# Kernel tuning notes

Hardware: AMD Instinct MI355X
Metric: run time of the kernel (lower is better)

Reference implementation:

```python
import jax, jax.numpy as jnp
from jax import lax
import numpy as np

D_MODEL = 1024
BATCH = 1
SEQ = 16384
DEPTH = 4
DEC_BATCH = 32
DEC_SEQ = 32
PAST_LEN = 2048

CHUNK = 64
D_FF = 4 * D_MODEL
N_AB_LAYERS = (DEPTH + 1) // 2
N_C_LAYERS = DEPTH // 2
RET_HEADS = 4
RET_DK = D_MODEL // 16
RET_DV = D_MODEL // 8
ROPE_BASE = 10000.0
HG_HEADS = 4
HG_DK = D_MODEL // 8
HG_DV = D_MODEL // 8
AB_IN = 2 * RET_HEADS * RET_DK + 2 * RET_HEADS * RET_DV + 2 * HG_HEADS * HG_DK + 2 * HG_HEADS * HG_DV
AB_OUT = RET_HEADS * RET_DV + HG_HEADS * HG_DV
RW_N = 64
RW_HEADS = D_MODEL // RW_N
RW_DECAY_LORA = 64
RW_AAA_LORA = 64
RW_MV_LORA = 32
RW_GATE_LORA = 160
NORM_EPS = 1e-6
RW_LN_EPS = 64e-5


def _rmsnorm(x, g):
    xf = x.astype(jnp.float32)
    y = xf * lax.rsqrt(jnp.mean(xf * xf, -1, keepdims=True) + NORM_EPS)
    return (y * g.astype(jnp.float32)).astype(x.dtype)


def _head_rms(o):
    return o * lax.rsqrt(jnp.mean(o * o, -1, keepdims=True) + NORM_EPS)


def _rotary(x, pos):
    half = x.shape[-1] // 2
    inv = ROPE_BASE ** (-jnp.arange(half, dtype=jnp.float32) / half)
    ang = pos[:, None] * inv[None, :]
    cos = jnp.cos(ang)[None, :, None, :]
    sin = jnp.sin(ang)[None, :, None, :]
    x1, x2 = x[..., :half], x[..., half:]
    return jnp.concatenate([x1 * cos - x2 * sin, x1 * sin + x2 * cos], -1)


def _chunked_scan(step, s0, *seqs):
    b, t = seqs[0].shape[:2]
    l = min(t, CHUNK)
    n = t // l
    blocks = tuple(jnp.moveaxis(a.reshape((b, n, l) + a.shape[2:]), 1, 0) for a in seqs)
    s, out = lax.scan(lambda s, xs: step(s, *xs), s0, blocks)
    out = jnp.moveaxis(out, 0, 1)
    return out.reshape((b, t) + out.shape[3:]), s


def _retention_step(s, q, k, v):
    l = q.shape[1]
    log_g = jnp.log1p(-jnp.exp2(-5.0 - jnp.arange(RET_HEADS, dtype=jnp.float32)))
    idx = jnp.arange(l, dtype=jnp.float32)
    rel = idx[:, None] - idx[None, :]
    dmat = jnp.exp(jnp.where(rel[None] >= 0, rel[None] * log_g[:, None, None], -jnp.inf))
    scores = jnp.einsum('bihd,bjhd->bhij', q, k) * dmat
    inner = jnp.einsum('bhij,bjhe->bihe', scores, v)
    cross = jnp.einsum('bihd,bhde->bihe', q, s) * jnp.exp((idx[:, None] + 1.0) * log_g[None, :])[None, :, :, None]
    k_dec = k * jnp.exp((l - 1.0 - idx)[:, None] * log_g[None, :])[None, :, :, None]
    s_new = jnp.exp(l * log_g)[None, :, None, None] * s + jnp.einsum('bjhd,bjhe->bhde', k_dec, v)
    return s_new, inner + cross


def _hgrn2_step(s, q, k, v, log_f):
    l = q.shape[1]
    b = jnp.cumsum(log_f, axis=1)
    causal = jnp.tril(jnp.ones((l, l), dtype=bool))
    diff = b[:, :, None] - b[:, None, :]
    decay = jnp.exp(jnp.where(causal[None, :, :, None, None], diff, -jnp.inf))
    attn = jnp.einsum('bihc,bjhc,bijhc->bhij', q, k, decay)
    inner = jnp.einsum('bhij,bjhe->bihe', attn, v)
    cross = jnp.einsum('bihc,bhce->bihe', q * jnp.exp(b), s)
    b_last = b[:, -1:]
    s_new = jnp.exp(b_last[:, 0])[..., None] * s + jnp.einsum('bjhc,bjhe->bhce', k * jnp.exp(b_last - b), v)
    return s_new, inner + cross


def _mix_ab(h, pos, s_ret, s_hg, w_in, lb, hg_g, w_out):
    f32 = jnp.float32
    bsz, t, _ = h.shape
    z = (h @ w_in).astype(f32)
    widths = [RET_HEADS * RET_DK] * 2 + [RET_HEADS * RET_DV] * 2 + [HG_HEADS * HG_DK] * 2 + [HG_HEADS * HG_DV] * 2
    cuts = [int(c) for c in np.cumsum(widths)[:-1]]
    q_a, k_a, v_a, g_a, q_b, f_b, i_b, g_b = jnp.split(z, cuts, axis=-1)
    q = _rotary(q_a.reshape(bsz, t, RET_HEADS, RET_DK), pos) * (RET_DK ** -0.5)
    k = _rotary(k_a.reshape(bsz, t, RET_HEADS, RET_DK), pos)
    v = v_a.reshape(bsz, t, RET_HEADS, RET_DV)
    o_a, s_ret = _chunked_scan(_retention_step, s_ret.astype(f32), q, k, v)
    o_a = _head_rms(o_a).reshape(bsz, t, -1) * jax.nn.silu(g_a)
    lb = lb.reshape(HG_HEADS, HG_DK)
    zf = f_b.reshape(bsz, t, HG_HEADS, HG_DK)
    log_f = jnp.logaddexp(jnp.log(lb), jnp.log1p(-lb) + jax.nn.log_sigmoid(zf))
    k_b = (1.0 - lb) * jax.nn.sigmoid(-zf)
    q_h = jax.nn.silu(q_b).reshape(bsz, t, HG_HEADS, HG_DK)
    v_h = i_b.reshape(bsz, t, HG_HEADS, HG_DV)
    o_b, s_hg = _chunked_scan(_hgrn2_step, s_hg.astype(f32), q_h, k_b, v_h, log_f)
    o_b = (_head_rms(o_b) * hg_g.astype(f32)).reshape(bsz, t, -1) * jax.nn.sigmoid(g_b)
    out = jnp.concatenate([o_a, o_b], -1).astype(h.dtype) @ w_out
    return out, s_ret, s_hg


def _mix_rwkv(h, shift, s_wkv, v_first, vres, mu, w_rkv, w0, w1, w2, a0, a1, a2, g1, g2, k_k, k_a, r_k, ln_g, ln_b, w_out):
    f32 = jnp.float32
    bsz, t, d = h.shape
    prev = jnp.concatenate([shift[:, None].astype(h.dtype), h[:, :-1]], axis=1)
    xx = prev - h
    xr, xw, xk, xv, xa, xg = [h + xx * mu[i] for i in range(6)]
    r = (xr @ w_rkv[0]).astype(f32)
    k = (xk @ w_rkv[1]).astype(f32)
    v = (xv @ w_rkv[2]).astype(f32)
    if vres is None:
        v_first = v
    else:
        v0, v1, v2 = vres
        v = v + (v_first - v) * jax.nn.sigmoid((v0 + (xv @ v1) @ v2).astype(f32))
    w = -jax.nn.softplus(-(w0 + jnp.tanh(xw @ w1) @ w2).astype(f32)) - 0.5
    decay = jnp.exp(-jnp.exp(w))
    a = jax.nn.sigmoid((a0 + (xa @ a1) @ a2).astype(f32))
    g = jax.nn.sigmoid(xg @ g1) @ g2
    heads = lambda u: u.reshape(bsz, t, RW_HEADS, RW_N)
    kk = heads(k * k_k)
    kk = kk / jnp.maximum(jnp.sqrt(jnp.sum(kk * kk, -1, keepdims=True)), 1e-12)
    k_h = heads(k * (1.0 + (a - 1.0) * k_a))
    r_h, v_h, w_h, a_h = heads(r), heads(v), heads(decay), heads(a)

    def step(s, inp):
        r_t, w_t, k_t, v_t, kk_t, a_t = inp
        sa = jnp.einsum('bhij,bhj->bhi', s, -kk_t)
        s = s * w_t[:, :, None, :] + sa[..., None] * (kk_t * a_t)[:, :, None, :] + v_t[..., None] * k_t[:, :, None, :]
        return s, jnp.einsum('bhij,bhj->bhi', s, r_t)

    tm = lambda u: jnp.moveaxis(u, 1, 0)
    s_wkv, y = lax.scan(step, s_wkv.astype(f32), tuple(tm(u) for u in (r_h, w_h, k_h, v_h, kk, a_h)))
    y = tm(y)
    mean = jnp.mean(y, -1, keepdims=True)
    var = jnp.mean(jnp.square(y - mean), -1, keepdims=True)
    y = ((y - mean) * lax.rsqrt(var + RW_LN_EPS)).reshape(bsz, t, d) * ln_g + ln_b
    y = y + (jnp.sum(r_h * k_h * r_k, -1, keepdims=True) * v_h).reshape(bsz, t, d)
    out = (y * g).astype(h.dtype) @ w_out
    return out, s_wkv, h[:, -1], v_first


def _trunk(x, c, pos, s_ret, s_hg, s_wkv, s_shift, W):
    lb_all = jnp.cumsum(jax.nn.softmax(W['hg_lb'].astype(jnp.float32), axis=0), axis=0)
    lb_all = lb_all - lb_all[:1]
    cond = jax.nn.silu(c)
    new_ret, new_hg, new_wkv, new_shift = [], [], [], []
    v_first = None
    for layer in range(DEPTH):
        mod = cond @ W['mod_w'][layer] + W['mod_b'][layer]
        sh1, sc1, gt1, sh2, sc2, gt2 = [u[:, None] for u in jnp.split(mod, 6, axis=-1)]
        hmix = _rmsnorm(x, W['norm_mix_g'][layer]) * (1.0 + sc1) + sh1
        m = layer // 2
        if layer % 2 == 0:
            out, r_s, h_s = _mix_ab(hmix, pos, s_ret[m], s_hg[m], W['ab_w_in'][m], lb_all[m], W['hg_norm_g'][m], W['ab_w_out'][m])
            new_ret.append(r_s)
            new_hg.append(h_s)
        else:
            vres = None if m == 0 else (W['rw_v0'][m - 1], W['rw_v1'][m - 1], W['rw_v2'][m - 1])
            out, w_s, sh_s, v_first = _mix_rwkv(hmix, s_shift[m], s_wkv[m], v_first, vres, W['rw_mu'][m], W['rw_w_rkv'][m], W['rw_w0'][m], W['rw_w1'][m], W['rw_w2'][m], W['rw_a0'][m], W['rw_a1'][m], W['rw_a2'][m], W['rw_g1'][m], W['rw_g2'][m], W['rw_k_k'][m], W['rw_k_a'][m], W['rw_r_k'][m], W['rw_ln_g'][m], W['rw_ln_b'][m], W['rw_w_out'][m])
            new_wkv.append(w_s)
            new_shift.append(sh_s)
        x = x + gt1 * out
        hmlp = _rmsnorm(x, W['norm_mlp_g'][layer]) * (1.0 + sc2) + sh2
        x = x + gt2 * (jnp.square(jax.nn.relu(hmlp @ W['mlp_w1'][layer])) @ W['mlp_w2'][layer])
    y = _rmsnorm(x, W['final_g'])
    return (y, jnp.stack(new_ret).astype(s_ret.dtype), jnp.stack(new_hg).astype(s_hg.dtype),
            jnp.stack(new_wkv).astype(s_wkv.dtype), jnp.stack(new_shift).astype(s_shift.dtype))


def setup_inputs(seed: int = 0) -> dict:
    key = jax.random.key(seed)
    ks = iter(jax.random.split(key, 64))
    f32 = jnp.float32

    def nrm(shape, scale):
        return scale * jax.random.normal(next(ks), shape, f32)

    def uni(shape, lo, hi):
        return jax.random.uniform(next(ks), shape, f32, lo, hi)

    d = D_MODEL
    return {
        'x_prompt': nrm((BATCH, SEQ, d), 1.0),
        'x_sample': nrm((DEC_BATCH, DEC_SEQ, d), 1.0),
        'state_ret': nrm((N_AB_LAYERS, DEC_BATCH, RET_HEADS, RET_DK, RET_DV), 0.5),
        'state_hgrn': nrm((N_AB_LAYERS, DEC_BATCH, HG_HEADS, HG_DK, HG_DV), 0.5),
        'state_wkv': nrm((N_C_LAYERS, DEC_BATCH, RW_HEADS, RW_N, RW_N), 0.3),
        'state_shift': nrm((N_C_LAYERS, DEC_BATCH, d), 1.0),
        'c_prompt': nrm((BATCH, d), 1.0),
        'c_sample': nrm((DEC_BATCH, d), 1.0),
        'mod_w': nrm((DEPTH, d, 6 * d), 0.5 * d ** -0.5),
        'mod_b': nrm((DEPTH, 6 * d), 0.02),
        'norm_mix_g': 1.0 + nrm((DEPTH, d), 0.05),
        'norm_mlp_g': 1.0 + nrm((DEPTH, d), 0.05),
        'final_g': 1.0 + nrm((d,), 0.05),
        'mlp_w1': nrm((DEPTH, d, D_FF), d ** -0.5),
        'mlp_w2': nrm((DEPTH, D_FF, d), D_FF ** -0.5),
        'ab_w_in': nrm((N_AB_LAYERS, d, AB_IN), d ** -0.5),
# ... rest of the reference not shown
```

## Files before the change

kernel.hip:

```cpp
#include <hip/hip_runtime.h>
#include <cstdio>
#include <cstdint>

#define LAS __attribute__((address_space(3)))
#define GAS __attribute__((address_space(1)))
typedef unsigned short bf16_t;
typedef short bf16x8 __attribute__((ext_vector_type(8)));
typedef float f32x4 __attribute__((ext_vector_type(4)));
typedef float f32x2 __attribute__((ext_vector_type(2)));
typedef unsigned u32x4 __attribute__((ext_vector_type(4)));
typedef unsigned u32x2 __attribute__((ext_vector_type(2)));

#ifndef LOCAL_SKIP
#define LOCAL_SKIP 0
#endif
constexpr int D = 1024, MP = 16384, MS = 1024, M = MP + MS, NSEQ = 33, DFF = 4096, ABIN = 3584;
constexpr int NCHUNK = 288;
constexpr int SLOT_E = 4 * 8192 + 4 * 16384;
constexpr float NORM_EPS = 1e-6f, RW_LN_EPS = 64e-5f;

constexpr size_t MiB = 1u << 20;
constexpr size_t WS_CTL = 0, WS_MOD = 1 * MiB, ZERO_BYTES = 65536;
constexpr size_t WS_ROPE = 5 * MiB;
constexpr size_t WS_ARENA = 10 * MiB;
// ... 431 lines not shown
        for (int it = gw; it < NI; it += NGW) { int r = it;
            if (r < I_1) { transpose_item(w1, DFF, (bf16_t*)(ar + AR_W1), D, 0, 0, nullptr, 0, scr, r, lane); continue; } r -= I_1;
            if (r < I_2) { transpose_item(w2, D, (bf16_t*)(ar + AR_W2), DFF, 0, 0, nullptr, 0, scr, r, lane); continue; } r -= I_2;
            if (r < 3 * I_P) { const int p = r / I_P;
                transpose_item(wrkv + (size_t)p * D * D, D, wc1, 2048, p * D, 0, nullptr, 0, scr, r % I_P, lane); continue; } r -= 3 * I_P;
            transpose_item(wo, D, (bf16_t*)(ar + AR_WO), D, 0, 0, nullptr, 0, scr, r, lane); }
        const int gt = F.vcu * NT + tid, NG = F.G * NT;
        const float* lw1 = F.in[I_RW1] + (size_t)m * D * 64; const float* la1 = F.in[I_RA1] + (size_t)m * D * 64; const float* lv1 = F.in[I_RV1]; const float* lg1 = F.in[I_RG1] + (size_t)m * D * 160;
        for (int idx = gt; idx < 512 * 2048; idx += NG) { const int n = idx >> 11, k = idx & 2047, kk = k & 1023, nn = n & 255;
            const float* src = nullptr; int ns = 0, mi = 0, nc = 0;
            if (n < 256) { if (nn < 64) { src = lw1; ns = 64; mi = 1; nc = nn; } else if (nn < 128) { src = la1; ns = 64; mi = 4; nc = nn - 64; } else if (nn < 160 && m == 1) { src = lv1; ns = 32; mi = 3; nc = nn - 128; } }
            else if (nn < 160) { src = lg1; ns = 160; mi = 5; nc = nn; }
            float v = 0.f; if (src) { const float muv = mu[mi * D + kk]; v = src[(size_t)kk * ns + nc] * (k < 1024 ? 1.f - muv : muv); }
            wc1[(size_t)(3072 + n) * 2048 + k] = (bf16_t)f2bf(v); }
        bf16_t* wc2 = (bf16_t*)(ar + AR_WC2);
        const float* lw2 = F.in[I_RW2] + (size_t)m * 64 * D; const float* la2 = F.in[I_RA2] + (size_t)m * 64 * D; const float* lv2 = F.in[I_RV2]; const float* lg2 = F.in[I_RG2] + (size_t)m * 160 * D;
        for (int idx = gt; idx < 4096 * 256; idx += NG) { const int k = idx >> 12, n = idx & 4095, g = n >> 10, nn = n & 1023;
            const float* src = (g == 0) ? lw2 : (g == 1) ? la2 : (g == 2) ? lv2 : lg2; const int ks = (g == 0 || g == 1) ? 64 : (g == 2 ? 32 : 160);
            float v = 0.f; if (k < ks && !(g == 2 && m == 0)) v = src[(size_t)k * D + nn];
            wc2[(size_t)n * 256 + k] = (bf16_t)f2bf(v); }
    }
}

__device__ __forceinline__ void mod_phase(Frame& F) {
    const int tid = otid(); const int lane = tid & 63;
    const float* __restrict__ SC = (const float*)(F.ws + WS_MOD + 3584 * 1024);
    float* MOD = (float*)(F.ws + WS_MOD);
    LAS float* red = (LAS float*)F.lds;
    for (int task = F.vcu; task < 4 * 96; task += F.G) { const int l = task / 96, n = (task % 96) * 64 + lane, ks = F.wave;
        const float* w = F.in[I_MODW] + ((size_t)l * D + ks * 128) * 6144 + n;
        float acc[NSEQ];
#pragma unroll
        for (int s = 0; s < NSEQ; ++s) acc[s] = 0.f;
        for (int k = 0; k < 128; k += 4) { const float w0 = w[(size_t)k * 6144], w1 = w[(size_t)(k + 1) * 6144], w2 = w[(size_t)(k + 2) * 6144], w3 = w[(size_t)(k + 3) * 6144];
#pragma unroll
            for (int s = 0; s < NSEQ; ++s) { const f32x4 c4 = *(const f32x4*)(SC + s * D + ks * 128 + k); acc[s] += (c4[0] * w0 + c4[1] * w1) + (c4[2] * w2 + c4[3] * w3); } }
        __syncthreads();
#pragma unroll
        for (int s = 0; s < NSEQ; ++s) red[(F.wave * NSEQ + s) * 64 + lane] = acc[s];
        __syncthreads();
        for (int i = tid; i < NSEQ * 64; i += NT) { const int s = i >> 6, c = i & 63; float t = F.in[I_MODB][l * 6144 + (task % 96) * 64 + c];
#pragma unroll
            for (int q = 0; q < 8; ++q) t += red[(q * NSEQ + s) * 64 + c];
            MOD[((size_t)l * NSEQ + s) * 6144 + (task % 96) * 64 + c] = t; }
    }
    __syncthreads();
}

__device__ __forceinline__ void prologue(Frame& F) {
    const int tid = otid(); const int lane = tid & 63; (void)lane;
    const int gt = F.vcu * NT + tid, NG = F.G * NT;
    { f32x2* tab = (f32x2*)(F.ws + WS_ROPE);
// ... 70 lines not shown
                for (int j = 0; j < 4; ++j) v[j] = *(const LAS f32x4*)(xs + rr * 1024 + 4 * lane + 256 * j);
                norm_row<MODE>(F, layer, r, v, MOD, gvec, lane, ho);
                if (rr == 0) {
#pragma unroll
                    for (int j = 0; j < 4; ++j) hp[j] = *((const f32x4*)(F.in[I_SSHIFT] + ((size_t)m * 32 + sq) * D) + lane + 64 * j);
                } else { f32x4 pv[4];
#pragma unroll
                    for (int j = 0; j < 4; ++j) pv[j] = *(const LAS f32x4*)(xs + (rr - 1) * 1024 + 4 * lane + 256 * j);
                    hmix_calc(mp, gvec, pv, lane, hp); }
                write_mixes(F, m, r, ho, hp, lane); }
            __syncthreads(); }
    } else if constexpr (PEND > 0) {
        __syncthreads();
#pragma unroll
        for (int q = 0; q < 2; ++q) { const int idx = tid + q * NT, rr = idx >> 8, c4 = (idx & 255) * 4; const int r = r0s + rr; if (4 * F.vcu + rr < MS) {
                const int pn = c4 >> 8; const float* pb = (const float*)(F.ws + WS_PART) + ((size_t)((((r >> 8) - 64) * 4 + pn) * PEND) << 16) + (r & 255) * 256 + (c4 & 255);
                f32x4 acc = (f32x4){0.f, 0.f, 0.f, 0.f};
#pragma unroll
                for (int ks = 0; ks < PEND; ++ks) acc += *(const f32x4*)(pb + ((size_t)ks << 16));
                const f32x4 g4 = *(const f32x4*)(gmod + (size_t)seq_of_row(r) * 6144 + c4); f32x4 x4 = FIRSTS ? *(const f32x4*)(F.in[I_XS] + (size_t)(r - MP) * D + c4) : *(const f32x4*)(F.out + (size_t)r * D + c4);
                x4 = x4 + g4 * acc; *(f32x4*)(F.out + (size_t)r * D + c4) = x4; *(LAS f32x4*)(xs + rr * 1024 + c4) = x4; } }
        __syncthreads();
    }
    for (int r = gw; r < MP; r += NGW) {
        const f32x4* xr = (const f32x4*)((FIRSTP ? F.in[I_XP] : F.out) + (size_t)r * D) + lane; f32x4 v[4], ho[4];
#pragma unroll
        for (int j = 0; j < 4; ++j) v[j] = xr[64 * j];
        if constexpr (MODE == 1) { f32x4 pv[4], hp[4];
#pragma unroll
            for (int j = 0; j < 4; ++j) pv[j] = (r > 0) ? *((const f32x4*)(F.out + (size_t)(r - 1) * D) + lane + 64 * j) : (f32x4){0.f, 0.f, 0.f, 0.f};
            norm_row<MODE>(F, layer, r, v, MOD, gvec, lane, ho);
            if (r > 0) hmix_calc(MOD, gvec, pv, lane, hp); else {
#pragma unroll
                for (int j = 0; j < 4; ++j) hp[j] = (f32x4){0.f, 0.f, 0.f, 0.f}; }
            write_mixes(F, m, r, ho, hp, lane);
        } else norm_row<MODE>(F, layer, r, v, MOD, gvec, lane, ho);
    }
    if constexpr (MODE != 1) {
        if (F.wave < 4 && 4 * F.vcu + F.wave < MS) { const int r = r0s + F.wave; f32x4 v[4], ho[4];
#pragma unroll
            for (int j = 0; j < 4; ++j) { if constexpr (PEND > 0) v[j] = *(const LAS f32x4*)(xs + F.wave * 1024 + 4 * lane + 256 * j); else v[j] = *((const f32x4*)(FIRSTS ? F.in[I_XS] + (size_t)(r - MP) * D : F.out + (size_t)r * D) + lane + 64 * j); }
            norm_row<MODE>(F, layer, r, v, MOD, gvec, lane, ho); } }
}

template <int MT, int NTT> __device__ __forceinline__ void wave_mm_nt(f32x4 (&acc)[MT][NTT], const LAS bf16_t* X, int ldx, const LAS bf16_t* Y, int ldy, int K, int fr, int fq) {
    for (int k0 = 0; k0 < K; k0 += 32) {
        bf16x8 xa[MT], yb[NTT];
// ... 169 lines not shown
            for (int u = 0; u < 8; ++u) { const unsigned pw = pk2(s0, s1); if constexpr (DRY) asm volatile("" :: "v"(pw)); else ST32[(size_t)(c0 + u) * NP + gt] = pw; s0 = d0[u] * s0 + bflo(kv[u]); s1 = d1[u] * s1 + bfhi(kv[u]); }
        }
        float* outp = hg ? F.out + O_HGP + (size_t)m * 65536 + head * 16384 : F.out + O_RETP + (size_t)m * 32768 + head * 8192;
        outp[(size_t)cch * 128 + e] = s0; outp[(size_t)(cch + 1) * 128 + e] = s1;
    } else {
        const int NG2 = F.G * NT - NP; if (NG2 <= 0) return;
        for (int idx = gt - NP; idx < 32 * NP; idx += NG2) { const int b = idx / NP, pr = idx % NP;
            const int eo = 2 * pr; const bool hg = eo >= 32768; const int eo2 = hg ? eo - 32768 : eo; const int head = hg ? eo2 >> 14 : eo2 >> 13; const int cch = hg ? (eo2 & 127) : (eo2 & 63); const int e = hg ? ((eo2 & 16383) >> 7) : ((eo2 & 8191) >> 6);
            float d0, d1; if (hg) { const f32x2 dd = *(const f32x2*)(DEC + ((size_t)(256 + b) * 4 + head) * 128 + cch); d0 = dd.x; d1 = dd.y; } else { d0 = d1 = __expf(32.f * log1pf(-exp2f(-5.f - (float)head))); }
            const size_t so = hg ? ((size_t)(m * 32 + b) * 4 + head) * 16384 : ((size_t)(m * 32 + b) * 4 + head) * 8192;
            const float* sin_ = (hg ? F.in[I_SHG] : F.in[I_SRET]) + so; float* sout = F.out + (hg ? O_HGS : O_RETS) + so;
            const float i0 = sin_[(size_t)cch * 128 + e], i1 = sin_[(size_t)(cch + 1) * 128 + e];
            const unsigned kv = ST32[(size_t)(256 + b) * NP + pr]; if constexpr (!DRY) ST32[(size_t)(256 + b) * NP + pr] = pk2(i0, i1);
            sout[(size_t)cch * 128 + e] = d0 * i0 + bflo(kv); sout[(size_t)(cch + 1) * 128 + e] = d1 * i1 + bfhi(kv); }
    }
}

constexpr int RL_AT = 0, RL_RT = 9216, RL_BT = 18432, RL_KT = 27648, RL_BHT = 36864, RL_KHT = 46080, RL_VT = 55296, RL_AAB = 64512, RL_AAK = 81920, RL_ARB = 91136, RL_ARK = 100352,
              RL_U0T = 109568, RL_VEC = 118784, RL_PSUM = 119808;
constexpr int RL_G = RL_AAB, RL_WW = RL_BT, RL_APT = RL_AAK;
constexpr int RL_PL = RL_AT, RL_RL = RL_BT, RL_Y0L = RL_BT + 4608, RL_QTL = RL_AAB, RL_S = RL_BHT;
__device__ __forceinline__ int pperm(int k) { return 32 * (k >> 5) + 8 * ((k >> 2) & 3) + 4 * ((k >> 4) & 1) + (k & 3); }

template <bool DRY = false> __device__ __forceinline__ void rwkv_out_epilogue(Frame& F, int m, const f32x4 (&y)[4], size_t row, int h, int fq) {
    bf16_t* RKV = (bf16_t*)(F.ws + WS_RKV); const bf16_t* GG = (const bf16_t*)(F.ws + WS_G); const float* BON = (const float*)(F.ws + WS_BON);
    float s1 = 0.f;
#pragma unroll
    for (int nt = 0; nt < 4; ++nt) s1 += (y[nt][0] + y[nt][1]) + (y[nt][2] + y[nt][3]);
    s1 += __shfl_xor(s1, 16); s1 += __shfl_xor(s1, 32);
    const float mean = s1 * (1.f / 64.f); float s2 = 0.f;
#pragma unroll
    for (int nt = 0; nt < 4; ++nt)
#pragma unroll
        for (int r = 0; r < 4; ++r) { const float d = y[nt][r] - mean; s2 += d * d; }
    s2 += __shfl_xor(s2, 16); s2 += __shfl_xor(s2, 32);
    const float rstd = 1.f / sqrtf(s2 * (1.f / 64.f) + RW_LN_EPS), bon = BON[row * 16 + h];
#pragma unroll
    for (int nt = 0; nt < 4; ++nt) { const int i = h * 64 + 16 * nt + 4 * fq;
        const f32x4 lg = *(const f32x4*)(F.in[I_RLNG] + m * D + i), lb = *(const f32x4*)(F.in[I_RLNB] + m * D + i);
        const u32x2 vv = *(const u32x2*)(RKV + row * 3072 + 2048 + i), gg = *(const u32x2*)(GG + row * D + i);
        const float v4[4] = {bflo(vv.x), bfhi(vv.x), bflo(vv.y), bfhi(vv.y)}, g4[4] = {bflo(gg.x), bfhi(gg.x), bflo(gg.y), bfhi(gg.y)}; float o[4];
#pragma unroll
        for (int r = 0; r < 4; ++r) o[r] = ((y[nt][r] - mean) * rstd * lg[r] + lb[r] + bon * v4[r]) * g4[r];
        u32x2 w; w.x = pk2(o[0], o[1]); w.y = pk2(o[2], o[3]); if constexpr (DRY) asm volatile("" :: "v"(w.x), "v"(w.y)); else *(u32x2*)(RKV + row * 3072 + i) = w; }
}

template <int S, int L> struct SubstQ {
    static constexpr int RQ = L / 4, NV4 = RQ / 4;
    static __device__ __forceinline__ void run(float (&x)[RQ], f32x4 (&aq)[3][NV4], const LAS float* ap) {
        if constexpr (S < L - 1) {
            if constexpr (S + 2 < L - 1) {
#pragma unroll
                for (int k = 0; k < NV4; ++k) aq[(S + 2) % 3][k] = *(const LAS f32x4*)(ap + (S + 2) * 68 + 4 * k);
            }
            constexpr int own = S / RQ, ctrl = own * 0x55;
            const float xs = __builtin_bit_cast(float, __builtin_amdgcn_update_dpp(0, __builtin_bit_cast(int, x[S % RQ]), ctrl, 0xf, 0xf, false));
#pragma unroll
            for (int k = 0; k < NV4; ++k) { x[4 * k] += aq[S % 3][k][0] * xs; x[4 * k + 1] += aq[S % 3][k][1] * xs; x[4 * k + 2] += aq[S % 3][k][2] * xs; x[4 * k + 3] += aq[S % 3][k][3] * xs;
                asm volatile("" : "+v"(x[4 * k]), "+v"(x[4 * k + 1]), "+v"(x[4 * k + 2]), "+v"(x[4 * k + 3])); }
            asm volatile("" ::: "memory");
            SubstQ<S + 1, L>::run(x, aq, ap);
        }
    }
};
struct RawRegs { u32x4 r, k, v, w, a; };
__device__ __forceinline__ void rwkv_load_raw(Frame& F, int u, int tid, RawRegs& raw) {
    const int c = u >> 4, h = u & 15; int r0, pos0; chunk_geom(c, r0, pos0); const int L = c < 256 ? 64 : 32; int t = tid >> 3; t = t < L ? t : 0;
// ... 128 lines not shown
              *(LAS u32x2*)(RLs + (it * 16 + fr) * 72 + n0) = p; *(LAS f32x4*)(Y0L + (it * 16 + fr) * 68 + n0) = y0[0][q]; }
          const int sb = c - 256; const float* sin_ = F.in[I_SWKV] + (((size_t)m * 32 + sb) * 16 + h) * 4096; float* sout = F.out + O_WKVS + (((size_t)m * 32 + sb) * 16 + h) * 4096;
          for (int it2 = tid; it2 < 64 * 16; it2 += NT) { const int i = it2 >> 4, j4 = (it2 & 15) * 4; const f32x4 sv = *(const f32x4*)(sin_ + i * 64 + j4); u32x2 p; p.x = pk2(sv[0], sv[1]); p.y = pk2(sv[2], sv[3]); *(LAS u32x2*)(Sl + i * 72 + j4) = p; }
          __syncthreads();
          if (w < 2) { f32x4 y[1][4];
#pragma unroll
              for (int q = 0; q < 4; ++q) y[0][q] = *(const LAS f32x4*)(Y0L + (w * 16 + fr) * 68 + q * 16 + 4 * fq);
              wave_mm_nt<1, 4>(y, RLs + w * 16 * 72, 72, Sl, 72, 64, fr, fq);
              rwkv_out_epilogue<DRY>(F, m, y[0], (size_t)(r0 + w * 16 + fr), h, fq); }
          else if (w < 6) { const int mi = w - 2; f32x4 tl[1][4];
#pragma unroll
              for (int q = 0; q < 4; ++q) { const int j = q * 16 + 4 * fq; const f32x4 sv = *(const f32x4*)(sin_ + (mi * 16 + fr) * 64 + j), gl4 = *(const LAS f32x4*)(GLV + j), qv = *(const LAS f32x4*)(QTL + (mi * 16 + fr) * 68 + j);
                  tl[0][q] = (f32x4){__expf(gl4[0]) * sv[0] + qv[0], __expf(gl4[1]) * sv[1] + qv[1], __expf(gl4[2]) * sv[2] + qv[2], __expf(gl4[3]) * sv[3] + qv[3]}; }
              wave_mm_nt<1, 4>(tl, Sl + mi * 16 * 72, 72, PL, 72, 64, fr, fq);
#pragma unroll
              for (int q = 0; q < 4; ++q) *(f32x4*)(sout + (mi * 16 + fr) * 64 + q * 16 + 4 * fq) = tl[0][q]; }
      }
    }
}

constexpr int SC_GRP = 4, SC_CH = 8192 + 2048 + 256, SC_LCH = 9216 + 2304 + 256, SC_LBUF = SC_GRP * SC_LCH;
template <int SKIP = 0> __device__ __forceinline__ void rwkv_scan_phase(Frame& F, int layer) {
    const int tid = otid(); const int lane = tid & 63, m = layer >> 1; const int b = blockIdx.x;
    if (b >= 64) return;
    const int h = 2 * (b & 7) + (b >> 5), sl = (b >> 3) & 3;
    const unsigned char* REC = F.ws + WS_REC;
    constexpr int NG = 256 / SC_GRP, DEPTH = 4;
    static_assert(NG % DEPTH == 0, "scan groups vs prefetch depth");
    if (F.wave != 0) {
        constexpr int NV = SC_GRP * SC_CH / 16, NLT = NT - 64, NPT = (NV + NLT - 1) / NLT;
        struct RegSet { u32x4 v[NPT]; };
        RegSet sets[DEPTH];
        unsigned poff[NPT], pdst[NPT];
#pragma unroll
        for (int q = 0; q < NPT; ++q) { int v = (tid - 64) + q * NLT; v = v < NV ? v : NV - 1; const int cc = v / (SC_CH / 16), o = (v % (SC_CH / 16)) * 16;
            poff[q] = (unsigned)(cc * REC_B + o + (o >= 10240 ? 6144 : (o >= 8192 ? sl * 2048 : 0)));
            const int lo = (o < 8192) ? (o >> 7) * 144 + (o & 127) : (o < 10240) ? 9216 + ((o - 8192) >> 7) * 144 + ((o - 8192) & 127) : 9216 + 2304 + (o - 10240);
            pdst[q] = (unsigned)(cc * SC_LCH + lo); }
        auto issue = [&](int g, RegSet& st) { const unsigned char* gb = REC + ((size_t)h * 256 + g * SC_GRP) * REC_B;
#pragma unroll
            for (int q = 0; q < NPT; ++q) st.v[q] = *(const u32x4*)(gb + poff[q]); };
        auto commit = [&](int buf, const RegSet& st) {
#pragma unroll
            for (int q = 0; q < NPT; ++q) *(LAS u32x4*)(F.lds + buf * SC_LBUF + pdst[q]) = st.v[q]; };
        if (!(SKIP & 2)) {
#pragma unroll
            for (int d = 0; d < DEPTH; ++d) issue(d, sets[d]);
// ... 36 lines not shown
                            for (int s = 0; s < 2; ++s) pn[mm][s] = *(const LAS bf16x8*)(cb + SC_LCH + pfo + mm * 2304 + s * 64); }
                    bf16x8 Tf[2];
#pragma unroll
                    for (int mm = 0; mm < 4; ++mm) { u32x2 p; p.x = pk2(T[mm][0], T[mm][1]); p.y = pk2(T[mm][2], T[mm][3]); *(u32x2*)(tdst + 16 * mm + 4 * q4) = p;
                        Tf[mm >> 1][(mm & 1) * 4 + 0] = (short)(p.x & 0xffffu); Tf[mm >> 1][(mm & 1) * 4 + 1] = (short)(p.x >> 16); Tf[mm >> 1][(mm & 1) * 4 + 2] = (short)(p.y & 0xffffu); Tf[mm >> 1][(mm & 1) * 4 + 3] = (short)(p.y >> 16); }
#pragma unroll
                    for (int mm = 0; mm < 4; ++mm) {
                        f32x4 acc = (f32x4){gv[mm][0] * T[mm][0] + bflo(qv[mm].x), gv[mm][1] * T[mm][1] + bfhi(qv[mm].x), gv[mm][2] * T[mm][2] + bflo(qv[mm].y), gv[mm][3] * T[mm][3] + bfhi(qv[mm].y)};
                        acc = __builtin_amdgcn_mfma_f32_16x16x32_bf16(pf[mm][0], Tf[0], acc, 0, 0, 0); acc = __builtin_amdgcn_mfma_f32_16x16x32_bf16(pf[mm][1], Tf[1], acc, 0, 0, 0);
                        T[mm] = acc; }
                    if (cc + 1 < SC_GRP) {
#pragma unroll
                        for (int mm = 0; mm < 4; ++mm) { pf[mm][0] = pn[mm][0]; pf[mm][1] = pn[mm][1]; } }
                }
            }
            __syncthreads();
        }
        float* outp = F.out + O_WKVP + ((size_t)m * 16 + h) * 4096 + (size_t)i * 64;
#pragma unroll
        for (int mm = 0; mm < 4; ++mm) *(f32x4*)(outp + 16 * mm + 4 * q4) = T[mm];
    }
}

template <bool DRY = false> __device__ __forceinline__ void rwkv_output_phase(Frame& F, int layer) {
    const int tid = otid(); const int lane = tid & 63, fr = lane & 15, fq = lane >> 4, m = layer >> 1;
    const bf16_t* RKV = (const bf16_t*)(F.ws + WS_RKV); const bf16_t* TST = (const bf16_t*)(F.ws + WS_TST);
    const int gw = F.vcu * NWAVES + F.wave, NGW = F.G * NWAVES;
    for (int u = gw; u < 256 * 16 * 4; u += NGW) { const int it = u & 3, h = (u >> 2) & 15, c = u >> 6;
        const size_t row = (size_t)(64 * c + 16 * it + fr); const bf16_t* ts = TST + ((size_t)h * 256 + c) * 4096;
        f32x4 y[4];
#pragma unroll
        for (int nt = 0; nt < 4; ++nt) { const u32x2 yv = *(const u32x2*)(RKV + row * 3072 + h * 64 + 16 * nt + 4 * fq); y[nt] = (f32x4){bflo(yv.x), bfhi(yv.x), bflo(yv.y), bfhi(yv.y)}; }
#pragma unroll
        for (int s = 0; s < 2; ++s) { const bf16x8 xa = *(const bf16x8*)(RKV + row * 3072 + 1024 + h * 64 + 32 * s + 8 * fq);
#pragma unroll
            for (int nt = 0; nt < 4; ++nt) { const bf16x8 yb = *(const bf16x8*)(ts + (16 * nt + fr) * 64 + 32 * s + 8 * fq); y[nt] = __builtin_amdgcn_mfma_f32_16x16x32_bf16(yb, xa, y[nt], 0, 0, 0); } }
        rwkv_out_epilogue<DRY>(F, m, y, row, h, fq);
    }
}

#define GRID_BAR() xcd_barrier(bar)
#ifndef PHASE_MASK
#define PHASE_MASK 0xffffffffu
#endif
#define PH(k) if (PHASE_MASK & (1u << (k)))
#ifndef REP_MASK
#define REP_MASK 0u
#endif
#define REP(k) (((REP_MASK) >> (k)) & 1u)
#ifndef LOCAL_SKIP
#define LOCAL_SKIP 0
#endif
#ifndef EXTRA_BARS
#define EXTRA_BARS 0
#endif
template <int layer> __device__ __forceinline__ void layer_body(Frame& F, const XcdBarrier& bar) {
    unsigned char* ws = F.ws; unsigned char* ar = ws + WS_ARENA;
    bf16_t* XN = (bf16_t*)(ws + WS_XN);
    const float* MOD = (const float*)(ws + WS_MOD);
    constexpr int m = layer >> 1; const float* modl = MOD + (size_t)layer * NSEQ * 6144;
    PH(1) for (int rep = 0; rep <= (int)REP(1); ++rep) if (layer > 0) convert_layer_weights(F, layer);
    if constexpr ((layer & 1) == 0) {
        PH(2) for (int rep = 0; rep <= (int)REP(2); ++rep) { if constexpr (layer == 0) norm_pass<0, 0, true, true>(F, layer); else norm_pass<0, 8>(F, layer, layer - 1, 5120); }
        GRID_BAR();
        PH(3) { using GC = pg8::Geo<D, D, D, 30, 0, 1 << 20, 0>; pg8::Gemm<GC> g{XN, (const bf16_t*)(ar + AR_WIN), nullptr}; pg8::StaticOrder S; S.init(M, ABIN, F.G, (int)blockIdx.x);
          pg8::EpiBf16<0> E{(bf16_t*)(ws + WS_Z), ABIN};
          pg8::gemm_phase<pg8::EpiBf16<0>, pg8::StaticOrder, GC, true, true>(F.lds, g, S, E);
          if (REP(3)) { pg8::EpiNull<true> EN; pg8::gemm_phase<pg8::EpiNull<true>, pg8::StaticOrder, GC, true, true>(F.lds, g, S, EN); } }
        GRID_BAR();
        PH(4) for (int rep = 0; rep <= (int)REP(4); ++rep) for (int u = F.vcu; u < NCHUNK * 8; u += F.G) { const int c = u >> 3, hh = (u + u / F.G) & 7;
            if (c < 256) { if (hh < 4) ab_summary_unit<64, false>(F, layer, c, hh); else ab_summary_unit<64, true>(F, layer, c, hh - 4); }
            else { if (hh < 4) ab_summary_unit<32, false>(F, layer, c, hh); else ab_summary_unit<32, true>(F, layer, c, hh - 4); } }
        GRID_BAR();
        PH(5) { if (REP(5)) ab_scan<true>(F, layer); ab_scan<false>(F, layer); }
        GRID_BAR();
        PH(6) for (int rep = 0; rep <= (int)REP(6); ++rep) for (int u = F.vcu; u < NCHUNK * 8; u += F.G) { const int c = u >> 3, hh = (u + u / F.G) & 7;
            if (c < 256) { if (hh < 4) ab_output_unit<64, false>(F, layer, c, hh); else ab_output_unit<64, true>(F, layer, c, hh - 4); }
            else { if (hh < 4) ab_output_unit<32, false>(F, layer, c, hh); else ab_output_unit<32, true>(F, layer, c, hh - 4); } }
        GRID_BAR();
        PH(7) { using GC = pg8::Geo<D, D, D, 30, 0, 1 << 20, 0>; pg8::Gemm<GC> g{XN, (const bf16_t*)(ar + AR_WOUT), nullptr}; pg8::StaticOrder S; S.init(MP, D, F.G, (int)blockIdx.x);
          pg8::EpiRes E{F.out, modl, 2048, (layer == 0) ? F.in[I_XP] : F.out};
          pg8::gemm_phase<pg8::EpiRes, pg8::StaticOrder, GC, true, true>(F.lds, g, S, E);
          if (REP(7)) { pg8::EpiNull<false> EN; pg8::gemm_phase<pg8::EpiNull<false>, pg8::StaticOrder, GC, true, true>(F.lds, g, S, EN); }
          using GC2 = pg8::Geo<D, D, 256, 30, 0, 1 << 20, 0, true>; pg8::Gemm<GC2> g2{XN, (const bf16_t*)(ar + AR_WOUT), nullptr}; pg8::SplitOrder S2{F.vcu, 4};
          pg8::EpiPartial E2{(float*)(ws + WS_PART), 4};
          pg8::gemm_phase<pg8::EpiPartial, pg8::SplitOrder, GC2, true, true>(F.lds, g2, S2, E2); }
        GRID_BAR();
    } else {
        PH(8) for (int rep = 0; rep <= (int)REP(8); ++rep) norm_pass<1, 8>(F, layer, layer - 1, 5120);
        GRID_BAR();
        PH(9) { using GCr = pg8::Geo<D, 2048, D, 2, M * D, 1 << 20, 0>; pg8::Gemm<GCr> gr{(const bf16_t*)(ws + WS_XMIX), (const bf16_t*)(ar + AR_WC1), nullptr}; pg8::StaticOrder Sr; Sr.init(M, 3072, F.G, (int)blockIdx.x);
          pg8::EpiRkv E{(bf16_t*)(ws + WS_RKV), (bf16_t*)(ws + WS_LO), (m == 0) ? (bf16_t*)(ws + WS_VFIRST) : nullptr};
          pg8::gemm_phase<pg8::EpiRkv, pg8::StaticOrder, GCr, true, true>(F.lds, gr, Sr, E);
          if (REP(9)) { pg8::EpiNull<true> EN; pg8::gemm_phase<pg8::EpiNull<true>, pg8::StaticOrder, GCr, true, true>(F.lds, gr, Sr, EN); }
          using GC = pg8::Geo<D, 2048, 2048, 30, 0, 16, -4096>; pg8::Gemm<GC> g{XN, (const bf16_t*)(ar + AR_WC1), (const bf16_t*)(ws + WS_PREVS)}; pg8::LoraOrder Sl{(int)blockIdx.x};
          pg8::gemm_phase<pg8::EpiRkv, pg8::LoraOrder, GC, true, true>(F.lds, g, Sl, E); }
        GRID_BAR();
        PH(10) { using GC = pg8::Geo<D, 256, 256, 2, 256, 1 << 20, 0>; pg8::Gemm<GC> g{(const bf16_t*)(ws + WS_LO), (const bf16_t*)(ar + AR_WC2), nullptr}; pg8::StaticOrder S; S.init(M, 4096, F.G, (int)blockIdx.x);
          pg8::EpiLora2 E{(bf16_t*)(ws + WS_WLOG), XN, (bf16_t*)(ws + WS_G), (bf16_t*)(ws + WS_RKV), (m == 1) ? (const bf16_t*)(ws + WS_VFIRST) : nullptr,
                          F.in[I_RW0] + m * D, F.in[I_RA0] + m * D, F.in[I_RV0]};
          pg8::gemm_phase<pg8::EpiLora2, pg8::StaticOrder, GC, true, true>(F.lds, g, S, E);
          if (REP(10)) { pg8::EpiNull<false> EN; pg8::gemm_phase<pg8::EpiNull<false>, pg8::StaticOrder, GC, true, true>(F.lds, g, S, EN); } }
        GRID_BAR();
        PH(11) { RawRegs raw; const int tid0 = otid(); int u = F.vcu; if (u < NCHUNK * 16) rwkv_load_raw(F, u, tid0, raw);
          for (; u < NCHUNK * 16; u += F.G) { const int c = u >> 4, hh = u & 15, un = (u + F.G < NCHUNK * 16) ? u + F.G : -1;
              if (c < 256) rwkv_local_unit<64>(F, layer, c, hh, raw, un); else rwkv_local_unit<32>(F, layer, c, hh, raw, un); } }
        GRID_BAR();
        PH(17) { if (REP(17)) rwkv_scan_phase<LOCAL_SKIP>(F, layer); rwkv_scan_phase<0>(F, layer); }
        GRID_BAR();
        PH(18) { if (REP(18)) rwkv_output_phase<true>(F, layer); rwkv_output_phase<false>(F, layer); }
        GRID_BAR();
        PH(12) { using GC = pg8::Geo<3072, D, D, 30, 0, 1 << 20, 0>; pg8::Gemm<GC> g{(const bf16_t*)(ws + WS_RKV), (const bf16_t*)(ar + AR_WO), nullptr}; pg8::StaticOrder S; S.init(MP, D, F.G, (int)blockIdx.x);
          pg8::EpiRes E{F.out, modl, 2048, F.out};
          pg8::gemm_phase<pg8::EpiRes, pg8::StaticOrder, GC, true, true>(F.lds, g, S, E);
          if (REP(12)) { pg8::EpiNull<false> EN; pg8::gemm_phase<pg8::EpiNull<false>, pg8::StaticOrder, GC, true, true>(F.lds, g, S, EN); }
          using GC2 = pg8::Geo<3072, D, 256, 30, 0, 1 << 20, 0, true>; pg8::Gemm<GC2> g2{(const bf16_t*)(ws + WS_RKV), (const bf16_t*)(ar + AR_WO), nullptr}; pg8::SplitOrder S2{F.vcu, 4};
          pg8::EpiPartial E2{(float*)(ws + WS_PART), 4};
          pg8::gemm_phase<pg8::EpiPartial, pg8::SplitOrder, GC2, true, true>(F.lds, g2, S2, E2); }
        GRID_BAR();
    }
    PH(13) for (int rep = 0; rep <= (int)REP(13); ++rep) norm_pass<2, 4, false, (layer == 0)>(F, layer, layer, 2048);
    GRID_BAR();
    PH(14) { using GC = pg8::Geo<D, D, D, 30, 0, 1 << 20, 0>; pg8::Gemm<GC> g{XN, (const bf16_t*)(ar + AR_W1), nullptr}; pg8::StaticOrder S; S.init(M, DFF, F.G, (int)blockIdx.x);
      pg8::EpiBf16<1> E{(bf16_t*)(ws + WS_H), DFF};
      pg8::gemm_phase<pg8::EpiBf16<1>, pg8::StaticOrder, GC, true, true>(F.lds, g, S, E);
          if (REP(14)) { pg8::EpiNull<true> EN; pg8::gemm_phase<pg8::EpiNull<true>, pg8::StaticOrder, GC, true, true>(F.lds, g, S, EN); } }
    GRID_BAR();
    PH(15) { using GC = pg8::Geo<DFF, DFF, DFF, 30, 0, 1 << 20, 0>; pg8::Gemm<GC> g{(const bf16_t*)(ws + WS_H), (const bf16_t*)(ar + AR_W2), nullptr}; pg8::StaticOrder S; S.init(MP, D, F.G, (int)blockIdx.x);
      pg8::EpiRes E{F.out, modl, 5120, F.out};
      for (int xb = 0; xb < EXTRA_BARS; ++xb) GRID_BAR();
      pg8::gemm_phase<pg8::EpiRes, pg8::StaticOrder, GC, true, true>(F.lds, g, S, E);
      if (REP(15)) { pg8::EpiNull<false> EN; pg8::gemm_phase<pg8::EpiNull<false>, pg8::StaticOrder, GC, true, true>(F.lds, g, S, EN); }
      using GC2 = pg8::Geo<DFF, DFF, 512, 30, 0, 1 << 20, 0, true>; pg8::Gemm<GC2> g2{(const bf16_t*)(ws + WS_H), (const bf16_t*)(ar + AR_W2), nullptr}; pg8::SplitOrder S2{F.vcu, 8};
      pg8::EpiPartial E2{(float*)(ws + WS_PART), 8};
      pg8::gemm_phase<pg8::EpiPartial, pg8::SplitOrder, GC2, true, true>(F.lds, g2, S2, E2); }
    GRID_BAR();
}

__global__ void __launch_bounds__(NT, 2) fwd_kernel(Args args) {
    extern __shared__ __attribute__((aligned(16))) unsigned char lds[];
    Frame F;
    F.lds = (LAS unsigned char*)lds; F.MISC = (volatile LAS unsigned*)(F.lds + MISC_OFF);
    F.wave = __builtin_amdgcn_readfirstlane(threadIdx.x >> 6);
    F.G = gridDim.x; { const int bx = blockIdx.x; F.vcu = (F.G % 8 == 0) ? (bx % 8) * (F.G / 8) + bx / 8 : bx; }
    F.in = args.in; F.out = args.out; F.ws = args.ws;
    for (int u = threadIdx.x; u < (LDS_BYTES - LDSCTL_OFF) / 4; u += NT) ((LAS unsigned*)(F.lds + LDSCTL_OFF))[u] = 0u;
    __syncthreads();
    XcdBarrier bar = xcd_barrier_post((unsigned*)(F.ws + WS_CTL) + CW_BAR, F.MISC + 8);
    PH(0) prologue(F);
    GRID_BAR();
    PH(0) mod_phase(F);
    GRID_BAR();
    layer_body<0>(F, bar); layer_body<1>(F, bar); layer_body<2>(F, bar); layer_body<3>(F, bar);
    PH(16) norm_pass<3, 8>(F, 0, 3, 5120);
}

extern "C" void kernel_launch(void* const* d_in, const int* in_sizes, int n_in, void* d_out, int out_size, void* d_ws, size_t ws_size, hipStream_t stream) {
    static int grid = 0;
    if (grid == 0) {
        if (n_in != 38 || out_size != 28706816 || ws_size < WS_END) { fprintf(stderr, "kernel_launch: unexpected problem (n_in %d, out %d, ws %zu; need ws >= %zu)\n", n_in, out_size, ws_size, (size_t)WS_END); grid = -1; return; }
        int dev = 0, cus = 0, per_cu = 0;
        if (hipGetDevice(&dev) != hipSuccess || hipDeviceGetAttribute(&cus, hipDeviceAttributeMultiprocessorCount, dev) != hipSuccess) { grid = -1; return; }
        if (hipFuncSetAttribute((const void*)fwd_kernel, hipFuncAttributeMaxDynamicSharedMemorySize, LDS_BYTES) != hipSuccess) { fprintf(stderr, "kernel_launch: hipFuncSetAttribute failed\n"); grid = -1; return; }
        if (hipOccupancyMaxActiveBlocksPerMultiprocessor(&per_cu, (const void*)fwd_kernel, NT, LDS_BYTES) != hipSuccess || per_cu < 1) { fprintf(stderr, "kernel_launch: occupancy query says %d\n", per_cu); per_cu = 1; }
        (void)hipGetLastError();
        grid = cus;
    }
    if (grid < 0) return;
    (void)hipMemsetAsync((char*)d_ws + WS_CTL, 0, ZERO_BYTES, stream);
    Args a{};
    for (int i = 0; i < 38; ++i) a.in[i] = (const float*)d_in[i];
    a.out = (float*)d_out; a.ws = (unsigned char*)d_ws;
    void* kargs[] = {&a};
    hipError_t e = hipLaunchCooperativeKernel((const void*)fwd_kernel, dim3(grid), dim3(NT), kargs, LDS_BYTES, stream);
// ... 3 lines not shown
```

Measured before the change: 4.202 ms.

## Overlap idle-block work: defer modulation GEMM, move sample local units, prefetch RWKV output

The upfront modulation phase now covers only layer 0. Layers 1-3 are computed by blocks beyond index 96 during the layer-0 retention scan, which leaves most blocks idle. Sample-chunk RWKV local units move from phase 11 into the scan phase, where blocks 64 and up were idle, and the MODE-1 norm pass skips the first 32 blocks. The RWKV output phase is software-pipelined with double-buffered register loads so the next unit's loads are issued before the current MFMA/epilogue. This adds register pressure and depends on the grid being larger than 96 blocks.

```diff
diff --git a/kernel.hip b/kernel.hip
--- a/kernel.hip
+++ b/kernel.hip
@@ -477,12 +477,12 @@
     }
 }
 
-__device__ __forceinline__ void mod_phase(Frame& F) {
+__device__ __forceinline__ void mod_phase(Frame& F, int l_lo, int l_hi, int wb, int nb) {
     const int tid = otid(); const int lane = tid & 63;
     const float* __restrict__ SC = (const float*)(F.ws + WS_MOD + 3584 * 1024);
     float* MOD = (float*)(F.ws + WS_MOD);
     LAS float* red = (LAS float*)F.lds;
-    for (int task = F.vcu; task < 4 * 96; task += F.G) { const int l = task / 96, n = (task % 96) * 64 + lane, ks = F.wave;
+    for (int task = l_lo * 96 + wb; task < l_hi * 96; task += nb) { const int l = task / 96, n = (task % 96) * 64 + lane, ks = F.wave;
         const float* w = F.in[I_MODW] + ((size_t)l * D + ks * 128) * 6144 + n;
         float acc[NSEQ];
 #pragma unroll
@@ -599,7 +599,8 @@
                 x4 = x4 + g4 * acc; *(f32x4*)(F.out + (size_t)r * D + c4) = x4; *(LAS f32x4*)(xs + rr * 1024 + c4) = x4; } }
         __syncthreads();
     }
-    for (int r = gw; r < MP; r += NGW) {
+    const int pgw = (MODE == 1) ? (F.vcu - 32) * NWAVES + F.wave : gw, PNGW = (MODE == 1) ? (F.G - 32) * NWAVES : NGW;
+    for (int r = pgw; r < MP && pgw >= 0; r += PNGW) {
         const f32x4* xr = (const f32x4*)((FIRSTP ? F.in[I_XP] : F.out) + (size_t)r * D) + lane; f32x4 v[4], ho[4];
 #pragma unroll
         for (int j = 0; j < 4; ++j) v[j] = xr[64 * j];
@@ -815,8 +816,17 @@
 constexpr int RL_PL = RL_AT, RL_RL = RL_BT, RL_Y0L = RL_BT + 4608, RL_QTL = RL_AAB, RL_S = RL_BHT;
 __device__ __forceinline__ int pperm(int k) { return 32 * (k >> 5) + 8 * ((k >> 2) & 3) + 4 * ((k >> 4) & 1) + (k & 3); }
 
-template <bool DRY = false> __device__ __forceinline__ void rwkv_out_epilogue(Frame& F, int m, const f32x4 (&y)[4], size_t row, int h, int fq) {
-    bf16_t* RKV = (bf16_t*)(F.ws + WS_RKV); const bf16_t* GG = (const bf16_t*)(F.ws + WS_G); const float* BON = (const float*)(F.ws + WS_BON);
+struct OutSide { u32x2 vv[4], gg[4]; f32x4 lg[4], lb[4]; float bon; };
+__device__ __forceinline__ void rwkv_out_side(Frame& F, int m, size_t row, int h, int fq, OutSide& o) {
+    const bf16_t* RKV = (const bf16_t*)(F.ws + WS_RKV); const bf16_t* GG = (const bf16_t*)(F.ws + WS_G); const float* BON = (const float*)(F.ws + WS_BON);
+    o.bon = BON[row * 16 + h];
+#pragma unroll
+    for (int nt = 0; nt < 4; ++nt) { const int i = h * 64 + 16 * nt + 4 * fq;
+        o.lg[nt] = *(const f32x4*)(F.in[I_RLNG] + m * D + i); o.lb[nt] = *(const f32x4*)(F.in[I_RLNB] + m * D + i);
+        o.vv[nt] = *(const u32x2*)(RKV + row * 3072 + 2048 + i); o.gg[nt] = *(const u32x2*)(GG + row * D + i); }
+}
+template <bool DRY = false> __device__ __forceinline__ void rwkv_out_core(Frame& F, const f32x4 (&y)[4], size_t row, int h, int fq, const OutSide& sd) {
+    bf16_t* RKV = (bf16_t*)(F.ws + WS_RKV);
     float s1 = 0.f;
 #pragma unroll
     for (int nt = 0; nt < 4; ++nt) s1 += (y[nt][0] + y[nt][1]) + (y[nt][2] + y[nt][3]);
@@ -827,15 +837,16 @@
 #pragma unroll
         for (int r = 0; r < 4; ++r) { const float d = y[nt][r] - mean; s2 += d * d; }
     s2 += __shfl_xor(s2, 16); s2 += __shfl_xor(s2, 32);
-    const float rstd = 1.f / sqrtf(s2 * (1.f / 64.f) + RW_LN_EPS), bon = BON[row * 16 + h];
-#pragma unroll
-    for (int nt = 0; nt < 4; ++nt) { const int i = h * 64 + 16 * nt + 4 * fq;
-        const f32x4 lg = *(const f32x4*)(F.in[I_RLNG] + m * D + i), lb = *(const f32x4*)(F.in[I_RLNB] + m * D + i);
-        const u32x2 vv = *(const u32x2*)(RKV + row * 3072 + 2048 + i), gg = *(const u32x2*)(GG + row * D + i);
+    const float rstd = 1.f / sqrtf(s2 * (1.f / 64.f) + RW_LN_EPS), bon = sd.bon;
+#pragma unroll
+    for (int nt = 0; nt < 4; ++nt) { const int i = h * 64 + 16 * nt + 4 * fq; const f32x4 lg = sd.lg[nt], lb = sd.lb[nt]; const u32x2 vv = sd.vv[nt], gg = sd.gg[nt];
         const float v4[4] = {bflo(vv.x), bfhi(vv.x), bflo(vv.y), bfhi(vv.y)}, g4[4] = {bflo(gg.x), bfhi(gg.x), bflo(gg.y), bfhi(gg.y)}; float o[4];
 #pragma unroll
         for (int r = 0; r < 4; ++r) o[r] = ((y[nt][r] - mean) * rstd * lg[r] + lb[r] + bon * v4[r]) * g4[r];
         u32x2 w; w.x = pk2(o[0], o[1]); w.y = pk2(o[2], o[3]); if constexpr (DRY) asm volatile("" :: "v"(w.x), "v"(w.y)); else *(u32x2*)(RKV + row * 3072 + i) = w; }
+}
+template <bool DRY = false> __device__ __forceinline__ void rwkv_out_epilogue(Frame& F, int m, const f32x4 (&y)[4], size_t row, int h, int fq) {
+    OutSide sd; rwkv_out_side(F, m, row, h, fq, sd); rwkv_out_core<DRY>(F, y, row, h, fq, sd);
 }
 
 template <int S, int L> struct SubstQ {
@@ -1010,7 +1021,10 @@
 constexpr int SC_GRP = 4, SC_CH = 8192 + 2048 + 256, SC_LCH = 9216 + 2304 + 256, SC_LBUF = SC_GRP * SC_LCH;
 template <int SKIP = 0> __device__ __forceinline__ void rwkv_scan_phase(Frame& F, int layer) {
     const int tid = otid(); const int lane = tid & 63, m = layer >> 1; const int b = blockIdx.x;
-    if (b >= 64) return;
+    if (b >= 64) {
+        if constexpr (SKIP == 0) { const int nb = (int)F.G - 64; RawRegs raw; int u = 256 * 16 + (b - 64); if (u < NCHUNK * 16) rwkv_load_raw(F, u, tid, raw);
+            for (; u < NCHUNK * 16; u += nb) { const int un = (u + nb < NCHUNK * 16) ? u + nb : -1; rwkv_local_unit<32>(F, layer, u >> 4, u & 15, raw, un); } }
+        return; }
     const int h = 2 * (b & 7) + (b >> 5), sl = (b >> 3) & 3;
     const unsigned char* REC = F.ws + WS_REC;
     constexpr int NG = 256 / SC_GRP, DEPTH = 4;
@@ -1093,20 +1107,42 @@
     }
 }
 
+struct OutMain { u32x2 y0[4]; bf16x8 xa[2]; bf16x8 yb[2][4]; };
 template <bool DRY = false> __device__ __forceinline__ void rwkv_output_phase(Frame& F, int layer) {
     const int tid = otid(); const int lane = tid & 63, fr = lane & 15, fq = lane >> 4, m = layer >> 1;
     const bf16_t* RKV = (const bf16_t*)(F.ws + WS_RKV); const bf16_t* TST = (const bf16_t*)(F.ws + WS_TST);
     const int gw = F.vcu * NWAVES + F.wave, NGW = F.G * NWAVES;
-    for (int u = gw; u < 256 * 16 * 4; u += NGW) { const int it = u & 3, h = (u >> 2) & 15, c = u >> 6;
+    auto issue = [&](int u, OutMain& mn, OutSide& sd) { const int it = u & 3, h = (u >> 2) & 15, c = u >> 6;
         const size_t row = (size_t)(64 * c + 16 * it + fr); const bf16_t* ts = TST + ((size_t)h * 256 + c) * 4096;
-        f32x4 y[4];
-#pragma unroll
-        for (int nt = 0; nt < 4; ++nt) { const u32x2 yv = *(const u32x2*)(RKV + row * 3072 + h * 64 + 16 * nt + 4 * fq); y[nt] = (f32x4){bflo(yv.x), bfhi(yv.x), bflo(yv.y), bfhi(yv.y)}; }
-#pragma unroll
-        for (int s = 0; s < 2; ++s) { const bf16x8 xa = *(const bf16x8*)(RKV + row * 3072 + 1024 + h * 64 + 32 * s + 8 * fq);
-#pragma unroll
-            for (int nt = 0; nt < 4; ++nt) { const bf16x8 yb = *(const bf16x8*)(ts + (16 * nt + fr) * 64 + 32 * s + 8 * fq); y[nt] = __builtin_amdgcn_mfma_f32_16x16x32_bf16(yb, xa, y[nt], 0, 0, 0); } }
-        rwkv_out_epilogue<DRY>(F, m, y, row, h, fq);
+#pragma unroll
+        for (int nt = 0; nt < 4; ++nt) mn.y0[nt] = *(const u32x2*)(RKV + row * 3072 + h * 64 + 16 * nt + 4 * fq);
+#pragma unroll
+        for (int s = 0; s < 2; ++s) { mn.xa[s] = *(const bf16x8*)(RKV + row * 3072 + 1024 + h * 64 + 32 * s + 8 * fq);
+#pragma unroll
+            for (int nt = 0; nt < 4; ++nt) mn.yb[s][nt] = *(const bf16x8*)(ts + (16 * nt + fr) * 64 + 32 * s + 8 * fq); }
+        rwkv_out_side(F, m, row, h, fq, sd); };
+    constexpr int NU = 256 * 16 * 4;
+    OutMain mA, mB; OutSide sA, sB;
+    int u = gw; if (u < NU) issue(u, mA, sA);
+    for (; u < NU; u += 2 * NGW) {
+        { int un = u + NGW; un = un < NU ? un : NU - 1; issue(un, mB, sB);
+          const int it = u & 3, h = (u >> 2) & 15, c = u >> 6; const size_t row = (size_t)(64 * c + 16 * it + fr); f32x4 y[4];
+#pragma unroll
+          for (int nt = 0; nt < 4; ++nt) y[nt] = (f32x4){bflo(mA.y0[nt].x), bfhi(mA.y0[nt].x), bflo(mA.y0[nt].y), bfhi(mA.y0[nt].y)};
+#pragma unroll
+          for (int s = 0; s < 2; ++s)
+#pragma unroll
+              for (int nt = 0; nt < 4; ++nt) y[nt] = __builtin_amdgcn_mfma_f32_16x16x32_bf16(mA.yb[s][nt], mA.xa[s], y[nt], 0, 0, 0);
+          rwkv_out_core<DRY>(F, y, row, h, fq, sA); }
+        { const int u1 = u + NGW; if (u1 < NU) { int un = u1 + NGW; un = un < NU ? un : NU - 1; issue(un, mA, sA);
+          const int it = u1 & 3, h = (u1 >> 2) & 15, c = u1 >> 6; const size_t row = (size_t)(64 * c + 16 * it + fr); f32x4 y[4];
+#pragma unroll
+          for (int nt = 0; nt < 4; ++nt) y[nt] = (f32x4){bflo(mB.y0[nt].x), bfhi(mB.y0[nt].x), bflo(mB.y0[nt].y), bfhi(mB.y0[nt].y)};
+#pragma unroll
+          for (int s = 0; s < 2; ++s)
+#pragma unroll
+              for (int nt = 0; nt < 4; ++nt) y[nt] = __builtin_amdgcn_mfma_f32_16x16x32_bf16(mB.yb[s][nt], mB.xa[s], y[nt], 0, 0, 0);
+          rwkv_out_core<DRY>(F, y, row, h, fq, sB); } }
     }
 }
 
@@ -1143,7 +1179,7 @@
             if (c < 256) { if (hh < 4) ab_summary_unit<64, false>(F, layer, c, hh); else ab_summary_unit<64, true>(F, layer, c, hh - 4); }
             else { if (hh < 4) ab_summary_unit<32, false>(F, layer, c, hh); else ab_summary_unit<32, true>(F, layer, c, hh - 4); } }
         GRID_BAR();
-        PH(5) { if (REP(5)) ab_scan<true>(F, layer); ab_scan<false>(F, layer); }
+        PH(5) { if (REP(5)) ab_scan<true>(F, layer); ab_scan<false>(F, layer); if (layer == 0 && F.vcu >= 96) mod_phase(F, 1, 4, F.vcu - 96, F.G - 96); }
         GRID_BAR();
         PH(6) for (int rep = 0; rep <= (int)REP(6); ++rep) for (int u = F.vcu; u < NCHUNK * 8; u += F.G) { const int c = u >> 3, hh = (u + u / F.G) & 7;
             if (c < 256) { if (hh < 4) ab_output_unit<64, false>(F, layer, c, hh); else ab_output_unit<64, true>(F, layer, c, hh - 4); }
@@ -1173,9 +1209,9 @@
           pg8::gemm_phase<pg8::EpiLora2, pg8::StaticOrder, GC, true, true>(F.lds, g, S, E);
           if (REP(10)) { pg8::EpiNull<false> EN; pg8::gemm_phase<pg8::EpiNull<false>, pg8::StaticOrder, GC, true, true>(F.lds, g, S, EN); } }
         GRID_BAR();
-        PH(11) { RawRegs raw; const int tid0 = otid(); int u = F.vcu; if (u < NCHUNK * 16) rwkv_load_raw(F, u, tid0, raw);
-          for (; u < NCHUNK * 16; u += F.G) { const int c = u >> 4, hh = u & 15, un = (u + F.G < NCHUNK * 16) ? u + F.G : -1;
-              if (c < 256) rwkv_local_unit<64>(F, layer, c, hh, raw, un); else rwkv_local_unit<32>(F, layer, c, hh, raw, un); } }
+        PH(11) { RawRegs raw; const int tid0 = otid(); int u = F.vcu; if (u < 256 * 16) rwkv_load_raw(F, u, tid0, raw);
+          for (; u < 256 * 16; u += F.G) { const int c = u >> 4, hh = u & 15, un = (u + F.G < 256 * 16) ? u + F.G : -1;
+              rwkv_local_unit<64>(F, layer, c, hh, raw, un); } }
         GRID_BAR();
         PH(17) { if (REP(17)) rwkv_scan_phase<LOCAL_SKIP>(F, layer); rwkv_scan_phase<0>(F, layer); }
         GRID_BAR();
@@ -1220,7 +1256,7 @@
     XcdBarrier bar = xcd_barrier_post((unsigned*)(F.ws + WS_CTL) + CW_BAR, F.MISC + 8);
     PH(0) prologue(F);
     GRID_BAR();
-    PH(0) mod_phase(F);
+    PH(0) mod_phase(F, 0, 1, F.vcu, F.G);
     GRID_BAR();
     layer_body<0>(F, bar); layer_body<1>(F, bar); layer_body<2>(F, bar); layer_body<3>(F, bar);
     PH(16) norm_pass<3, 8>(F, 0, 3, 5120);
```

After: 4.173 ms. Within noise of the previous version (-0.7%).
